# Kernel tuning notes

Measured on AMD Instinct MI355X. Metric: run time of the kernel, lower is better.

Reference implementation:

```python
import math
import jax, jax.numpy as jnp
from jax import lax

D_MODEL = 2048
BATCH = 2
SEQ = 4096
DEPTH = 4
DEC_BATCH = 1
DEC_SEQ = 8192

N_EVEN = (DEPTH + 1) // 2
N_ODD = DEPTH // 2
D_FF = 5632
NORM_EPS = 1e-6
HYENA_WIDTH = D_MODEL // 2
LRU_WIDTH = D_MODEL // 2
IN_EVEN = 3 * HYENA_WIDTH + 2 * LRU_WIDTH
HYENA_SHORT = 3
HYENA_EMB = 33
HYENA_BANDS = (HYENA_EMB - 1) // 2
HYENA_FILTER_ORDER = 64
HYENA_INNER = 2
HYENA_TARGET = 1e-2
HYENA_FAST = 0.3
HYENA_SLOW = 1.5
LRU_BLOCKS = 8
LRU_BLOCK = LRU_WIDTH // LRU_BLOCKS
LRU_CONV = 4
LRU_C = 8.0
ATT_HEADS = 16
ATT_HEAD_DIM = D_MODEL // (2 * ATT_HEADS)
ATT_V_DIM = 2 * ATT_HEAD_DIM
Q_BLOCK = 128
ROPE_THETA = 10000.0


def _rmsnorm(x, g):
    xf = x.astype(jnp.float32)
    y = xf * lax.rsqrt(jnp.mean(xf * xf, axis=-1, keepdims=True) + NORM_EPS)
    return (y * g.astype(jnp.float32)).astype(x.dtype)


def _swiglu(x, w1, w3, w2):
    return (jax.nn.silu(x @ w1) * (x @ w3)) @ w2


def _depthwise_conv(x, w, b, left):
    K = w.shape[0]
    L = x.shape[1]
    xp = jnp.pad(x, ((0, 0), (left, K - 1 - left), (0, 0)))
    y = b
    for j in range(K):
        y = y + xp[:, j:j + L] * w[j]
    return y


def _hyena_filter(L, w_in, b, w_hid, freq, w_out):
    f32 = jnp.float32
    pos = jnp.arange(L, dtype=f32)[:, None]
    t = pos / max(L - 1, 1)
    w = (2.0 * math.pi / L) * pos
    bands = jnp.linspace(1e-4, HYENA_BANDS - 1, HYENA_BANDS, dtype=f32)[None, :]
    z = jnp.concatenate([t, jnp.cos(bands * w), -jnp.sin(bands * w)], axis=-1)
    fr = freq.astype(f32)
    h = jnp.sin(fr * (z @ w_in.astype(f32) + b[0].astype(f32)))
    for j in range(HYENA_INNER):
        h = jnp.sin(fr * (h @ w_hid[j].astype(f32) + b[j + 1].astype(f32)))
    k = (h @ w_out.astype(f32)).reshape(L, 2, HYENA_WIDTH)
    deltas = jnp.abs(jnp.linspace(math.log(HYENA_TARGET) / HYENA_SLOW,
                                  math.log(HYENA_TARGET) / HYENA_FAST, HYENA_WIDTH, dtype=f32))
    decay = jnp.exp(-t * deltas[None, :])
    k = k * decay[:, None, :]
    return jnp.concatenate([k[:, 0], jnp.zeros((1, HYENA_WIDTH), f32), jnp.flip(k[1:, 1], axis=0)], axis=0)


def _fft_long_conv(u, k_two, bias):
    L = u.shape[1]
    uf = u.astype(jnp.float32)
    U = jnp.fft.rfft(uf, n=2 * L, axis=1)
    Kf = jnp.fft.rfft(k_two, n=2 * L, axis=0)
    y = jnp.fft.irfft(U * Kf[None], n=2 * L, axis=1)[:, :L]
    return (y + uf * bias.astype(jnp.float32)).astype(u.dtype)


def _hyena(p, conv_w, conv_b, f_w_in, f_b, f_w_hid, f_freq, f_w_out, h_bias):
    L = p.shape[1]
    uc = _depthwise_conv(p, conv_w, conv_b, (HYENA_SHORT - 1) // 2)
    x0 = uc[..., :HYENA_WIDTH]
    x1 = uc[..., HYENA_WIDTH:2 * HYENA_WIDTH]
    v = uc[..., 2 * HYENA_WIDTH:]
    k_two = _hyena_filter(L, f_w_in, f_b, f_w_hid, f_freq, f_w_out)
    return x0 * _fft_long_conv(v * x1, k_two, h_bias)


def _lin_combine(e1, e2):
    a1, b1 = e1
    a2, b2 = e2
    return a1 * a2, a2 * b1 + b2


def _rg_lru_direction(xb, wa, ba, wx, bx, lam, reverse):
    B, L, W = xb.shape
    f32 = jnp.float32
    xf = xb.astype(f32)
    xr = xf.reshape(B, L, LRU_BLOCKS, LRU_BLOCK)
    r = jax.nn.sigmoid(jnp.einsum('blnc,ncd->blnd', xr, wa.astype(f32)).reshape(B, L, W) + ba.astype(f32))
    i = jax.nn.sigmoid(jnp.einsum('blnc,ncd->blnd', xr, wx.astype(f32)).reshape(B, L, W) + bx.astype(f32))
    log_a = -LRU_C * r * jax.nn.softplus(-lam.astype(f32))
    a = jnp.exp(log_a)
    b = jnp.sqrt(-jnp.expm1(2.0 * log_a)) * (i * xf)
    _, h = lax.associative_scan(_lin_combine, (a, b), reverse=reverse, axis=1)
    return h


def _rg_lru_block(pg, pl, conv_w, conv_b, wa, ba, wx, bx, lam):
    gate = jax.nn.gelu(pg)
    xb = _depthwise_conv(pl, conv_w, conv_b, LRU_CONV // 2)
    h = (_rg_lru_direction(xb, wa[0], ba[0], wx[0], bx[0], lam[0], False)
         + _rg_lru_direction(xb, wa[1], ba[1], wx[1], bx[1], lam[1], True))
    return h.astype(pg.dtype) * gate


def _rope(L, dim, dtype):
    inv = ROPE_THETA ** (-jnp.arange(0, dim, 2, dtype=jnp.float32) / dim)
    ang = jnp.arange(L, dtype=jnp.float32)[:, None] * inv[None, :]
    ang = jnp.concatenate([ang, ang], axis=-1)
    return jnp.cos(ang).astype(dtype), jnp.sin(ang).astype(dtype)


def _apply_rope(x, cos, sin):
    half = x.shape[-1] // 2
    rot = jnp.concatenate([-x[..., half:], x[..., :half]], axis=-1)
    return x * cos + rot * sin


def _diff_attention(x, w_qkv, lam_vec, subln_g, w_o, lambda_init):
    B, L, _ = x.shape
    qkv = x @ w_qkv
    q = qkv[..., :D_MODEL].reshape(B, L, ATT_HEADS, 2, ATT_HEAD_DIM)
    k = qkv[..., D_MODEL:2 * D_MODEL].reshape(B, L, ATT_HEADS, 2, ATT_HEAD_DIM)
    v = qkv[..., 2 * D_MODEL:].reshape(B, L, ATT_HEADS, ATT_V_DIM)
    cos, sin = _rope(L, ATT_HEAD_DIM, x.dtype)
    cos = cos[None, :, None, None, :]
    sin = sin[None, :, None, None, :]
    q = _apply_rope(q, cos, sin) * (ATT_HEAD_DIM ** -0.5)
    k = _apply_rope(k, cos, sin)
    lv = lam_vec.astype(jnp.float32)
    lam = jnp.exp(jnp.sum(lv[0] * lv[1])) - jnp.exp(jnp.sum(lv[2] * lv[3])) + lambda_init
    nb = L // Q_BLOCK
    qb = jnp.moveaxis(q.reshape(B, nb, Q_BLOCK, ATT_HEADS, 2, ATT_HEAD_DIM), 1, 0)

    def block(qblk):
        s = jnp.einsum('bqhcd,bkhcd->bhcqk', qblk, k).astype(jnp.float32)
        p = jax.nn.softmax(s, axis=-1)
        a = p[:, :, 0] - lam * p[:, :, 1]
        return jnp.einsum('bhqk,bkhe->bqhe', a.astype(v.dtype), v)

    o = jnp.moveaxis(lax.map(block, qb), 0, 1).reshape(B, L, ATT_HEADS, ATT_V_DIM)
    o = _rmsnorm(o, subln_g) * (1.0 - lambda_init)
    return o.reshape(B, L, ATT_HEADS * ATT_V_DIM) @ w_o


def _trunk(x, ffn_norm, ffn_w1, ffn_w3, ffn_w2, mix_norm, final_norm,
           even_w_in, hyena_conv_w, hyena_conv_b, hyena_filt_w_in, hyena_filt_b, hyena_filt_w_hid,
           hyena_filt_freq, hyena_filt_w_out, hyena_bias, lru_conv_w, lru_conv_b, lru_wa, lru_ba,
           lru_wx, lru_bx, lru_lambda, even_w_out, attn_w_qkv, attn_lambda, attn_subln, attn_w_o):
    for i in range(DEPTH):
        x = x + 0.5 * _swiglu(_rmsnorm(x, ffn_norm[i, 0]), ffn_w1[i, 0], ffn_w3[i, 0], ffn_w2[i, 0])
        h = _rmsnorm(x, mix_norm[i])
        j = i // 2
        if i % 2 == 0:
            p = h @ even_w_in[j]
            ph = p[..., :3 * HYENA_WIDTH]
            pg = p[..., 3 * HYENA_WIDTH:3 * HYENA_WIDTH + LRU_WIDTH]
            pl = p[..., 3 * HYENA_WIDTH + LRU_WIDTH:]
            yh = _hyena(ph, hyena_conv_w[j], hyena_conv_b[j], hyena_filt_w_in[j], hyena_filt_b[j],
                        hyena_filt_w_hid[j], hyena_filt_freq[j], hyena_filt_w_out[j], hyena_bias[j])
            yl = _rg_lru_block(pg, pl, lru_conv_w[j], lru_conv_b[j], lru_wa[j], lru_ba[j],
                               lru_wx[j], lru_bx[j], lru_lambda[j])
            x = x + jnp.concatenate([yh, yl], axis=-1) @ even_w_out[j]
        else:
            lambda_init = 0.8 - 0.6 * math.exp(-0.3 * i)
            x = x + _diff_attention(h, attn_w_qkv[j], attn_lambda[j], attn_subln[j], attn_w_o[j], lambda_init)
        x = x + 0.5 * _swiglu(_rmsnorm(x, ffn_norm[i, 1]), ffn_w1[i, 1], ffn_w3[i, 1], ffn_w2[i, 1])
    return _rmsnorm(x, final_norm)


def setup_inputs(seed: int = 0) -> dict:
    key = jax.random.key(seed)
    ks = jax.random.split(key, 32)
    f32 = jnp.float32

    def nrm(k, shape, scale):
        return jax.random.normal(k, shape, f32) * scale

    def gain(k, shape):
        return 1.0 + 0.05 * jax.random.normal(k, shape, f32)

    u = jax.random.uniform(ks[22], (N_EVEN, 2, LRU_WIDTH), f32, 0.9, 0.999)
    a0 = u ** (1.0 / LRU_C)
    lru_lambda = jnp.log(a0) - jnp.log1p(-a0)
    return {
        "x_prompt": nrm(ks[0], (BATCH, SEQ, D_MODEL), 1.0),
        "x_sample": nrm(ks[1], (DEC_BATCH, DEC_SEQ, D_MODEL), 1.0),
        "ffn_norm": gain(ks[2], (DEPTH, 2, D_MODEL)),
        "ffn_w1": nrm(ks[3], (DEPTH, 2, D_MODEL, D_FF), D_MODEL ** -0.5),
        "ffn_w3": nrm(ks[4], (DEPTH, 2, D_MODEL, D_FF), D_MODEL ** -0.5),
        "ffn_w2": nrm(ks[5], (DEPTH, 2, D_FF, D_MODEL), D_FF ** -0.5),
        "mix_norm": gain(ks[6], (DEPTH, D_MODEL)),
        "final_norm": gain(ks[7], (D_MODEL,)),
        "even_w_in": nrm(ks[8], (N_EVEN, D_MODEL, IN_EVEN), D_MODEL ** -0.5),
        "hyena_conv_w": nrm(ks[9], (N_EVEN, HYENA_SHORT, 3 * HYENA_WIDTH), HYENA_SHORT ** -0.5),
        "hyena_conv_b": nrm(ks[10], (N_EVEN, 3 * HYENA_WIDTH), 0.02),
        "hyena_filt_w_in": nrm(ks[11], (N_EVEN, HYENA_EMB, HYENA_FILTER_ORDER), HYENA_EMB ** -0.5),
        "hyena_filt_b": nrm(ks[12], (N_EVEN, HYENA_INNER + 1, HYENA_FILTER_ORDER), 0.1),
        "hyena_filt_w_hid": nrm(ks[13], (N_EVEN, HYENA_INNER, HYENA_FILTER_ORDER, HYENA_FILTER_ORDER), HYENA_FILTER_ORDER ** -0.5),
        "hyena_filt_freq": gain(ks[14], (N_EVEN, HYENA_FILTER_ORDER)),
        "hyena_filt_w_out": nrm(ks[15], (N_EVEN, HYENA_FILTER_ORDER, 2 * HYENA_WIDTH), 0.1 * HYENA_FILTER_ORDER ** -0.5),
        "hyena_bias": nrm(ks[16], (N_EVEN, HYENA_WIDTH), 0.5),
        "lru_conv_w": nrm(ks[17], (N_EVEN, LRU_CONV, LRU_WIDTH), LRU_CONV ** -0.5),
        "lru_conv_b": nrm(ks[18], (N_EVEN, LRU_WIDTH), 0.02),
        "lru_wa": nrm(ks[19], (N_EVEN, 2, LRU_BLOCKS, LRU_BLOCK, LRU_BLOCK), LRU_BLOCK ** -0.5),
        "lru_ba": nrm(ks[20], (N_EVEN, 2, LRU_WIDTH), 0.02),
        "lru_wx": nrm(ks[21], (N_EVEN, 2, LRU_BLOCKS, LRU_BLOCK, LRU_BLOCK), LRU_BLOCK ** -0.5),
        "lru_bx": nrm(ks[23], (N_EVEN, 2, LRU_WIDTH), 0.02),
        "lru_lambda": lru_lambda,
        "even_w_out": nrm(ks[24], (N_EVEN, HYENA_WIDTH + LRU_WIDTH, D_MODEL), (HYENA_WIDTH + LRU_WIDTH) ** -0.5),
        "attn_w_qkv": nrm(ks[25], (N_ODD, D_MODEL, 3 * D_MODEL), D_MODEL ** -0.5),
        "attn_lambda": nrm(ks[26], (N_ODD, 4, ATT_HEAD_DIM), 0.1),
        "attn_subln": gain(ks[27], (N_ODD, ATT_V_DIM)),
# ... rest of the reference not shown
```

## Files before the change

kernel.hip:

```cpp
#ifdef CPU_TEST
#include <cmath>
#include <cstdint>
#include <cstddef>
#define HD inline
#else
#include <hip/hip_runtime.h>
#include <cstdio>
#include <cstdint>
#define HD __host__ __device__ __forceinline__
#endif

#if defined(CFG_SMALL)
constexpr int D_MODEL = 256, BATCH = 2, SEQ = 64, DEPTH = 4, DEC_SEQ = 128, D_FF = 512, ATT_HEADS = 2;
#elif defined(CFG_EMU)
constexpr int D_MODEL = 256, BATCH = 2, SEQ = 128, DEPTH = 4, DEC_SEQ = 256, D_FF = 512, ATT_HEADS = 2;
#else
constexpr int D_MODEL = 2048, BATCH = 2, SEQ = 4096, DEPTH = 4, DEC_SEQ = 8192, D_FF = 5632, ATT_HEADS = 16;
#endif
constexpr int M = BATCH * SEQ + DEC_SEQ;
constexpr int N_EVEN = (DEPTH + 1) / 2, N_ODD = DEPTH / 2;
constexpr int HW = D_MODEL / 2, LW = D_MODEL / 2, IN_EVEN = 3 * HW + 2 * LW;
constexpr int FO = 64, EMB = 33, BANDS = 16;
constexpr int LRU_BLOCKS = 8, LB = LW / LRU_BLOCKS;
constexpr int DH = D_MODEL / (2 * ATT_HEADS), DV = 2 * DH;
// ... 481 lines not shown
    const int t = wave_sgpr * 64 + lane;
    Frame F; F.lds = lds; F.tid = t; F.lane = lane; F.wave = wave_sgpr;
    int b = blockIdx.x; asm volatile("" : "+s"(b));
    F.bid = b; F.G = gridDim.x; F.gtid = b * NTHREADS + t; F.gsize = F.G * NTHREADS; F.gw = b * NWAVES + F.wave; F.ngw = F.G * NWAVES;
    return F;
}
typedef const Args __attribute__((address_space(4))) CArgs;
__device__ __forceinline__ const CArgs* opaque_args() { const CArgs* a = (const CArgs*)__builtin_amdgcn_kernarg_segment_ptr(); asm volatile("" : "+s"(a)); return a; }
__device__ __forceinline__ float wave_sum(float v, int lane) {
#pragma unroll
    for (int o = 1; o < 64; o <<= 1) v += __builtin_bit_cast(float, __builtin_amdgcn_ds_bpermute((lane ^ o) << 2, __builtin_bit_cast(int, v)));
    return v;
}
__device__ __forceinline__ void transpose_tile(const float* W, int ldn, int K, int k0, int n0, bf16* WT, int drow0, LAS float* scr, int lane, const float* gain) {
    float tv[32];
    const float* wp = W + (size_t)(k0 + (lane >> 5)) * ldn + n0 + (lane & 31);
#pragma unroll
    for (int i = 0; i < 32; ++i) tv[i] = wp[(size_t)(2 * i) * ldn];
#pragma unroll
    for (int i = 0; i < 32; ++i) scr[(2 * i + (lane >> 5)) * 33 + (lane & 31)] = tv[i];
    LDS_WAIT(); asm volatile("" ::: "memory");
    const int c = lane & 7;
    float gk[8];
#pragma unroll
    for (int e = 0; e < 8; ++e) gk[e] = gain ? gain[k0 + 8 * c + e] : 1.0f;
#pragma unroll
    for (int j = 0; j < 4; ++j) { const int n = (lane >> 3) + 8 * j; const LAS float* s = scr + (8 * c) * 33 + n;
        v4u o; o.x = pk2(s[0 * 33] * gk[0], s[1 * 33] * gk[1]); o.y = pk2(s[2 * 33] * gk[2], s[3 * 33] * gk[3]); o.z = pk2(s[4 * 33] * gk[4], s[5 * 33] * gk[5]); o.w = pk2(s[6 * 33] * gk[6], s[7 * 33] * gk[7]);
        *(v4u*)(WT + (size_t)(drow0 + n) * K + k0 + 8 * c) = o; }
    LDS_WAIT(); asm volatile("" ::: "memory");
}
__device__ __forceinline__ void rms_row_to_bf16(const float* xrow, const float* g, bf16* orow, int lane) {
    const f32x4* xr = (const f32x4*)xrow + lane; const f32x4* gr = (const f32x4*)g + lane;
    f32x4 v[8]; float s = 0.f;
#pragma unroll
    for (int j = 0; j < 8; ++j) { v[j] = xr[64 * j]; s += (v[j].x * v[j].x + v[j].y * v[j].y) + (v[j].z * v[j].z + v[j].w * v[j].w); }
    const float rstd = 1.f / sqrtf(wave_sum(s, lane) * (1.f / D_MODEL) + NORM_EPS);
    unsigned long long* o8 = (unsigned long long*)orow + lane;
#pragma unroll
    for (int j = 0; j < 8; ++j) { const f32x4 gg = gr[64 * j];
        o8[64 * j] = (unsigned long long)pk2(v[j].x * rstd * gg.x, v[j].y * rstd * gg.y) | ((unsigned long long)pk2(v[j].z * rstd * gg.z, v[j].w * rstd * gg.w) << 32); }
}
__device__ __forceinline__ void rms_row_inplace_f32(float* xrow, const float* g, int lane) {
    f32x4* xr = (f32x4*)xrow + lane; const f32x4* gr = (const f32x4*)g + lane;
    f32x4 v[8]; float s = 0.f;
#pragma unroll
    for (int j = 0; j < 8; ++j) { v[j] = xr[64 * j]; s += (v[j].x * v[j].x + v[j].y * v[j].y) + (v[j].z * v[j].z + v[j].w * v[j].w); }
    const float rstd = 1.f / sqrtf(wave_sum(s, lane) * (1.f / D_MODEL) + NORM_EPS);
#pragma unroll
    for (int j = 0; j < 8; ++j) { const f32x4 gg = gr[64 * j]; xr[64 * j] = (f32x4){v[j].x * rstd * gg.x, v[j].y * rstd * gg.y, v[j].z * rstd * gg.z, v[j].w * rstd * gg.w}; }
}
static_assert(D_MODEL == 2048, "row helpers assume 2048-wide rows");

__device__ __forceinline__ void filter_chain_item(const CArgs& a, LAS float* hrow, int i) {
    const int q = i % FO, tt = (i / FO) % FILT_T, j = i / (FO * FILT_T);
    const float fq = a.in[14][j * FO + q];
    float h;
    {
      int L, pos; filt_pos(tt, L, pos);
      const float fp = (float)pos, tn = fp / (float)(L - 1 > 1 ? L - 1 : 1), wv = (6.283185307179586f / (float)L) * fp;
      const int e = q <= BANDS ? q - 1 : q - 1 - BANDS; const float band = 1e-4f + (float)e * ((float)(BANDS - 1) - 1e-4f) / (float)(BANDS - 1);
      float z = tn;
      if (q >= 1 && q <= BANDS) z = cosf(band * wv); else if (q > BANDS && q <= 2 * BANDS) z = -sinf(band * wv);
      LAS float* zrow = hrow + FO; zrow[q] = z;
      const float* w_in = a.in[11] + j * EMB * FO + q;
      float acc = a.in[12][j * 3 * FO + q];
#pragma unroll
      for (int k = 0; k < EMB; ++k) acc += zrow[k] * w_in[k * FO];
      h = sinf(fq * acc); }
#pragma unroll 1
    for (int layer = 0; layer < 2; ++layer) { const float* w = a.in[13] + (size_t)(j * 2 + layer) * FO * FO + q;
        hrow[q] = h;
        float acc = a.in[12][j * 3 * FO + (layer + 1) * FO + q];
#pragma unroll 8
        for (int r = 0; r < FO; ++r) acc += hrow[r] * w[r * FO];
        h = sinf(fq * acc); }
    ((float*)(a.ws + WS_FH) + (size_t)2 * N_EVEN * FILT_T * FO)[i] = h;
}
__device__ __forceinline__ void phase_prologue0(const Frame& F, const CArgs& a) {
    LAS float* scr = (LAS float*)(F.lds + RING_OFF + F.wave * 16384);
    unsigned char* ws = a.ws;
    constexpr int KT = D_MODEL / 64;
    constexpr int I_UP = KT * (UP_N / 32), I_DN = (D_FF / 64) * (D_MODEL / 32), I_EIN = KT * (IN_EVEN / 32), I_SQ = KT * (D_MODEL / 32), I_QKV = KT * (QKV_N / 32);
    constexpr int T_UP = 8 * I_UP, T_DN = 8 * I_DN, T_EIN = 2 * I_EIN, T_SQ = 2 * I_SQ, T_QKV = 2 * I_QKV;
    constexpr int NITEMS = T_UP + T_DN + T_EIN + T_SQ + T_QKV + T_SQ;
    LAS float* hrow = (LAS float*)(F.lds + RING_OFF + F.wave * 16384 + 12288);
    constexpr int FN = N_EVEN * FILT_T * FO; int fi = F.gtid, cnt = 0;
    for (int it = F.gw; it < NITEMS; it += F.ngw) {
        if (cnt++ % 6 == 0 && fi < FN) { filter_chain_item(a, hrow, fi); fi += F.gsize; }
        int r = it;
        if (r < T_UP) { const int mi = r / I_UP, q = r % I_UP, nblk = UP_N / 32, kb = q / nblk, nb = q % nblk, dn0 = 32 * nb;
            int which, col; up_row_src(dn0, which, col);
            const float* W = (which ? a.in[4] : a.in[3]) + (size_t)mi * D_MODEL * D_FF;
            transpose_tile(W, D_FF, D_MODEL, 64 * kb, col, (bf16*)(ws + WS_WUP + (size_t)mi * UP_BYTES), dn0, scr, F.lane, a.in[2] + (size_t)mi * D_MODEL); continue; }
        r -= T_UP;
        if (r < T_DN) { const int mi = r / I_DN, q = r % I_DN, nblk = D_MODEL / 32, kb = q / nblk, nb = q % nblk;
            transpose_tile(a.in[5] + (size_t)mi * D_FF * D_MODEL, D_MODEL, D_FF, 64 * kb, 32 * nb, (bf16*)(ws + WS_WDN + (size_t)mi * DN_BYTES), 32 * nb, scr, F.lane, nullptr); continue; }
        r -= T_DN;
        if (r < T_EIN) { const int mi = r / I_EIN, q = r % I_EIN, nblk = IN_EVEN / 32, kb = q / nblk, nb = q % nblk;
            transpose_tile(a.in[8] + (size_t)mi * D_MODEL * IN_EVEN, IN_EVEN, D_MODEL, 64 * kb, 32 * nb, (bf16*)(ws + WS_WEIN + (size_t)mi * EIN_BYTES), 32 * nb, scr, F.lane, a.in[6] + (size_t)(2 * mi) * D_MODEL); continue; }
        r -= T_EIN;
        if (r < T_SQ) { const int mi = r / I_SQ, q = r % I_SQ, nblk = D_MODEL / 32, kb = q / nblk, nb = q % nblk;
            transpose_tile(a.in[24] + (size_t)mi * D_MODEL * D_MODEL, D_MODEL, D_MODEL, 64 * kb, 32 * nb, (bf16*)(ws + WS_WEOUT + (size_t)mi * SQ_BYTES), 32 * nb, scr, F.lane, nullptr); continue; }
        r -= T_SQ;
        if (r < T_QKV) { const int mi = r / I_QKV, q = r % I_QKV, nblk = QKV_N / 32, kb = q / nblk, nb = q % nblk;
            transpose_tile(a.in[25] + (size_t)mi * D_MODEL * QKV_N, QKV_N, D_MODEL, 64 * kb, qkv_row_src(32 * nb), (bf16*)(ws + WS_WQKV + (size_t)mi * QKVW_BYTES), 32 * nb, scr, F.lane, a.in[6] + (size_t)(2 * mi + 1) * D_MODEL); continue; }
        r -= T_QKV;
        { const int mi = r / I_SQ, q = r % I_SQ, nblk = D_MODEL / 32, kb = q / nblk, nb = q % nblk;
            transpose_tile(a.in[28] + (size_t)mi * D_MODEL * D_MODEL, D_MODEL, D_MODEL, 64 * kb, 32 * nb, (bf16*)(ws + WS_WWO + (size_t)mi * SQ_BYTES), 32 * nb, scr, F.lane, nullptr); }
    }
    for (int i = F.gtid; i < N_EVEN * 2 * LW; i += F.gsize) ((float*)(ws + WS_NSP))[i] = -8.0f * softplusf_(-a.in[23][i]);
    { bf16* xb = (bf16*)(ws + WS_H); unsigned long long* rs0 = (unsigned long long*)(ws + WS_ROWSS);
      for (int m = F.gw; m < M; m += F.ngw) { const float* src = m < BATCH * SEQ ? a.in[0] + (size_t)m * D_MODEL : a.in[1] + (size_t)(m - BATCH * SEQ) * D_MODEL;
          const f32x4* xr = (const f32x4*)src + F.lane; f32x4* o = (f32x4*)(a.out + (size_t)m * D_MODEL) + F.lane; unsigned long long* o8 = (unsigned long long*)(xb + (size_t)m * D_MODEL) + F.lane; float s = 0.f;
#pragma unroll
          for (int j = 0; j < 8; ++j) { const f32x4 v = xr[64 * j]; o[64 * j] = v; s += (v.x * v.x + v.y * v.y) + (v.z * v.z + v.w * v.w); o8[64 * j] = (unsigned long long)pk2(v.x, v.y) | ((unsigned long long)pk2(v.z, v.w) << 32); }
          s = wave_sum(s, F.lane); if (F.lane == 0) rs0[m] = (unsigned long long)(s * 16777216.0f); } }
    { float* tab = (float*)(ws + WS_ROPE);
      for (int i = F.gtid; i < DEC_SEQ * (DH / 2); i += F.gsize) { const int d = i % (DH / 2), t = i / (DH / 2); const float inv = powf(10000.0f, -(float)(2 * d) / (float)DH), ang = (float)t * inv; tab[2 * i] = cosf(ang); tab[2 * i + 1] = sinf(ang); } }
    { bf16* lwt = (bf16*)(ws + WS_LWT);
      for (int i = F.gtid; i < (int)(N_EVEN * LWT_LAYER); i += F.gsize) { const int cc = i % LB, d = (i / LB) % LB, n = (i / (LB * LB)) % LRU_BLOCKS, ty = (i / (LB * LB * LRU_BLOCKS)) % 2, dir = (i / (LB * LB * LRU_BLOCKS * 2)) % 2, j = i / (LB * LB * LRU_BLOCKS * 4);
          lwt[i] = (bf16)f2bf((ty ? a.in[21] : a.in[19])[((((size_t)j * 2 + dir) * LRU_BLOCKS + n) * LB + cc) * LB + d]); } }
    for (; fi < FN; fi += F.gsize) filter_chain_item(a, hrow, fi);
}
__device__ __forceinline__ void phase_filter_hidden(const Frame& F, const CArgs& a, int layer) {
    const float* src = (const float*)(a.ws + WS_FH) + (size_t)layer * N_EVEN * FILT_T * FO; float* dst = (float*)(a.ws + WS_FH) + (size_t)(layer + 1) * N_EVEN * FILT_T * FO;
    for (int i = F.gtid; i < N_EVEN * FILT_T * FO; i += F.gsize) { const int q = i % FO, j = i / (FO * FILT_T);
        dst[i] = el_filt_hid(src + (size_t)(i / FO) * FO, a.in[13] + (size_t)(j * 2 + layer) * FO * FO, a.in[12] + j * 3 * FO + (layer + 1) * FO, a.in[14] + j * FO, q); }
}
__device__ __forceinline__ void phase_norm(const Frame& F, const float* x, const float* g, bf16* h) {
    for (int m = F.gw; m < M; m += F.ngw) rms_row_to_bf16(x + (size_t)m * D_MODEL, g, h + (size_t)m * D_MODEL, F.lane);
}
#ifdef CPU_EMU
#define LAS
#define DEVFN inline
typedef short bf16x8 __attribute__((ext_vector_type(8)));
typedef short s16x4 __attribute__((ext_vector_type(4)));
typedef float f32x16 __attribute__((ext_vector_type(16)));
typedef unsigned u32x4 __attribute__((ext_vector_type(4)));
#define MFMA32(a, b, c) emu::mfma32(a, b, c)
#define MFMA16F32(a, b, c) emu::mfma16f32(a, b, c)
#define LDS_TR16(p) emu::tr16(p)
#define BPERM(i, v) emu::bpermute(i, v)
#define SYNC() emu::bsync()
#define ANY(p) emu::any(p)
#define CVTPK(lo, hi) emu::cvt_pk_bf16(lo, hi)
#define EXP2(x) exp2f(x)
#define RCP(x) (1.0f / (x))
#define UNIFORM(x) (x)
#define OPAQUE_V(x) ((void)0)
#define GLDS16(gp, lp) memcpy((unsigned char*)(lp) + 16 * emu::lane, (const void*)(gp), 16)
#define WAITV(n) ((void)0)
#define BAR_RAW() emu::bsync()
#else
#define DEVFN __device__ __forceinline__
typedef short bf16x8 __attribute__((ext_vector_type(8)));
typedef short s16x4 __attribute__((ext_vector_type(4)));
typedef float f32x16 __attribute__((ext_vector_type(16)));
typedef unsigned u32x4 __attribute__((ext_vector_type(4)));
#define MFMA32(a, b, c) __builtin_amdgcn_mfma_f32_32x32x16_bf16(a, b, c, 0, 0, 0)
#define MFMA16F32(a, b, c) __builtin_amdgcn_mfma_f32_16x16x4f32(a, b, c, 0, 0, 0)
#define LDS_TR16(p) __builtin_amdgcn_ds_read_tr16_b64_v4i16((LAS s16x4*)(p))
#define BPERM(i, v) __builtin_amdgcn_ds_bpermute(i, v)
#define SYNC() __syncthreads()
#define ANY(p) (__builtin_amdgcn_ballot_w64(p) != 0ull)
typedef __bf16 bf16x2_t __attribute__((ext_vector_type(2)));
typedef float f32x2_t __attribute__((ext_vector_type(2)));
DEVFN unsigned cvt_pk_visible(float lo, float hi) { const f32x2_t v = {lo, hi}; return __builtin_bit_cast(unsigned, __builtin_convertvector(v, bf16x2_t)); }
#define CVTPK(lo, hi) cvt_pk_visible(lo, hi)
#define EXP2(x) __builtin_amdgcn_exp2f(x)
#define RCP(x) __builtin_amdgcn_rcpf(x)
#define UNIFORM(x) __builtin_amdgcn_readfirstlane(x)
#define OPAQUE_V(x) asm volatile("" : "+v"(x))
DEVFN void glds16_asm(const void* gsrc, unsigned lds_dst) { unsigned keep;
    asm volatile("s_mov_b32 %0, m0\n\ts_mov_b32 m0, %2\n\ts_nop 0\n\tglobal_load_lds_dwordx4 %1, off\n\ts_mov_b32 m0, %0" : "=&s"(keep) : "v"(gsrc), "s"(lds_dst) : "memory"); }
#define GLDS16(gp, lp) glds16_asm((const void*)(gp), (unsigned)__builtin_amdgcn_readfirstlane((int)(unsigned)(size_t)(lp)))
#define WAITV(n) asm volatile("s_waitcnt vmcnt(" #n ")" ::: "memory")
#define BAR_RAW() do { asm volatile("s_waitcnt lgkmcnt(0)" ::: "memory"); __builtin_amdgcn_s_barrier(); asm volatile("" ::: "memory"); } while (0)
#endif
DEVFN float bperm_f(int byte_idx, float v) { return __builtin_bit_cast(float, BPERM(byte_idx, __builtin_bit_cast(int, v))); }
DEVFN unsigned off_b(unsigned row, unsigned ch) { return 256u * row + 16u * (ch ^ (((row & 3) << 2) | ((row >> 2) & 3))); }

constexpr int AT_QROWS = 128, AT_KT = 64;
#ifndef AT_SHIFT_THR
#define AT_SHIFT_THR 60.f
#endif
DEVFN void attn_phase(LAS unsigned char* lds, const bf16* qkv, bf16* Y, const float* subln, const unsigned* kmax2  , float lam, float omli, int tid, int bid, int G) {
    const int lane = tid & 63, wave = UNIFORM(tid >> 6), comp = wave & 1, grp = wave >> 2, qg = wave >> 1, h5 = lane >> 5, l31 = lane & 31;
    constexpr int NQB = M / AT_QROWS, NU = NQB * ATT_HEADS;
    const unsigned blk = (lane >> 4) & 1, qq = (lane & 15) >> 2, pp = lane & 3;
    unsigned vb8[2][4];
#pragma unroll
    for (int t8 = 0; t8 < 2; ++t8)
#pragma unroll
        for (int eb = 0; eb < 4; ++eb) vb8[t8][eb] = off_b(4 * h5 + qq + 8 * t8, 4 * eb + 2 * blk + (pp >> 1)) + 8 * (pp & 1);
    for (int un = bid; un < NU; un += G) {
        const int head = un % ATT_HEADS, qblk = un / ATT_HEADS, m0 = qblk * AT_QROWS;
        const int row0 = m0 < BATCH * SEQ ? (m0 / SEQ) * SEQ : BATCH * SEQ, len = m0 < BATCH * SEQ ? SEQ : DEC_SEQ, ntiles = len / AT_KT;
        const int myrow = m0 + 32 * qg + l31;
        bf16x8 qf[4];
#pragma unroll
        for (int ks = 0; ks < 4; ++ks) qf[ks] = *(const bf16x8*)(qkv + (size_t)myrow * QKV_N + (head * 2 + comp) * DH + 16 * ks + 8 * h5);
        f32x16 O[4];
#pragma unroll
        for (int eb = 0; eb < 4; ++eb)
#pragma unroll
            for (int r = 0; r < 16; ++r) O[eb][r] = 0.f;
        unsigned goff[2];
#pragma unroll
        for (int jq = 0; jq < 2; ++jq) { const int q = 2 * wave + jq, prow = 4 * q + (lane >> 4), pch = (lane & 15) ^ ((((lane >> 4) & 3) << 2) | (q & 3)); goff[jq] = (unsigned)((prow * QKV_N + pch * 8) * 2); }
        const unsigned char* gkb = (const unsigned char*)(qkv + (size_t)row0 * QKV_N + D_MODEL + head * 2 * DH);
        const unsigned char* gvb = (const unsigned char*)(qkv + (size_t)row0 * QKV_N + 2 * D_MODEL + head * DV);
#define AT_DMA(tile) do { const size_t tb_ = (size_t)(tile) * AT_KT * QKV_N * 2; LAS unsigned char* sl_ = lds + (unsigned)((tile) & 3) * 32768u + (unsigned)wave * 2048u; \
            GLDS16(gkb + tb_ + goff[0], sl_); GLDS16(gkb + tb_ + goff[1], sl_ + 1024); GLDS16(gvb + tb_ + goff[0], sl_ + 16384); GLDS16(gvb + tb_ + goff[1], sl_ + 16384 + 1024); } while (0)
        AT_DMA(0);
        if (ntiles > 1) AT_DMA(1);
        float lrun = 0.f; f32x16 Cneg;
        { float qs2 = 0.f;
#pragma unroll
          for (int ks = 0; ks < 4; ++ks)
#pragma unroll
              for (int e = 0; e < 8; ++e) { const float qv = bf2f((unsigned)(unsigned short)qf[ks][e]); qs2 += qv * qv; }
          qs2 += bperm_f((lane ^ 32) << 2, qs2);
          const int sq = m0 < BATCH * SEQ ? m0 / SEQ : BATCH; const float km2 = __builtin_bit_cast(float, kmax2[sq * 2 * ATT_HEADS + head * 2 + comp]);
          const float mneg = -sqrtf(qs2 * km2) * 1.01f;
#pragma unroll
          for (int r = 0; r < 16; ++r) Cneg[r] = mneg; }
        if (ntiles > 1) { WAITV(4); } else { WAITV(0); }
        BAR_RAW();
        unsigned pk[2][8];
#define AT_LOADV(dst, g) do { _Pragma("unroll") for (int eb = 0; eb < 4; ++eb) { dst[2 * eb] = LDS_TR16(vp_[0][eb] + 4096 * (g)); dst[2 * eb + 1] = LDS_TR16(vp_[1][eb] + 4096 * (g)); } } while (0)
#define AT_MMA4(src, g) do { const u32x4 pw = (u32x4){pk[(g) >> 1][4 * ((g) & 1)], pk[(g) >> 1][4 * ((g) & 1) + 1], pk[(g) >> 1][4 * ((g) & 1) + 2], pk[(g) >> 1][4 * ((g) & 1) + 3]}; const bf16x8 pf = __builtin_bit_cast(bf16x8, pw); \
                _Pragma("unroll") for (int eb = 0; eb < 4; ++eb) { const bf16x8 vf = __builtin_shufflevector(src[2 * eb], src[2 * eb + 1], 0, 1, 2, 3, 4, 5, 6, 7); \
                    O[eb] = MFMA32(vf, pf, O[eb]); } } while (0)
#define AT_PV(slot) do { const LAS unsigned char* Vb_ = lds + (unsigned)(slot) * 32768u + 16384u; s16x4 va[8], vb[8]; const LAS unsigned char* vp_[2][4]; \
            _Pragma("unroll") for (int t8 = 0; t8 < 2; ++t8) _Pragma("unroll") for (int eb = 0; eb < 4; ++eb) vp_[t8][eb] = Vb_ + vb8[t8][eb];     \
            AT_LOADV(va, 0); AT_LOADV(vb, 1); AT_MMA4(va, 0); AT_LOADV(va, 2); AT_MMA4(vb, 1); AT_LOADV(vb, 3); AT_MMA4(va, 2); AT_MMA4(vb, 3); } while (0)
#define AT_TILELOOP(C0_) \
        for (int t = 0; t < ntiles; ++t) { \
            const bool more = t + 2 < ntiles; \
            if (more) AT_DMA(t + 2); \
            if (grp == 1 && t > 0) AT_PV((t - 1) & 3); \
            const LAS unsigned char* Kb = lds + (unsigned)(t & 3) * 32768u; \
            f32x16 S[2]; bf16x8 kfr[2][4]; \
        _Pragma("unroll") \
            for (int kb = 0; kb < 2; ++kb) \
        _Pragma("unroll") \
                for (int ks = 0; ks < 4; ++ks) kfr[kb][ks] = *(const LAS bf16x8*)(Kb + off_b(32 * kb + l31, 8 * comp + 2 * ks + h5)); \
        _Pragma("unroll") \
            for (int kb = 0; kb < 2; ++kb) S[kb] = MFMA32(kfr[kb][0], qf[0], C0_); \
        _Pragma("unroll") \
            for (int ks = 1; ks < 4; ++ks) \
        _Pragma("unroll") \
                for (int kb = 0; kb < 2; ++kb) S[kb] = MFMA32(kfr[kb][ks], qf[ks], S[kb]); \
            float psum = 0.f; \
        _Pragma("unroll") \
            for (int kb = 0; kb < 2; ++kb) \
        _Pragma("unroll") \
                for (int i = 0; i < 8; ++i) { const float p0 = EXP2(S[kb][2 * i]), p1 = EXP2(S[kb][2 * i + 1]); psum += p0 + p1; pk[kb][i] = CVTPK(p0, p1); } \
            lrun += psum; \
            if (grp == 0) AT_PV(t & 3); \
            if (more) WAITV(4); else WAITV(0); \
            BAR_RAW(); \
        }
        { const f32x16 Z16 = {0.f, 0.f, 0.f, 0.f, 0.f, 0.f, 0.f, 0.f, 0.f, 0.f, 0.f, 0.f, 0.f, 0.f, 0.f, 0.f};
          if (ANY(Cneg[0] < -(AT_SHIFT_THR))) { AT_TILELOOP(Cneg) } else { AT_TILELOOP(Z16) } }
#undef AT_TILELOOP
        if (grp == 1) AT_PV((ntiles - 1) & 3);
        SYNC();
#undef AT_LOADV
#undef AT_MMA4
#undef AT_PV
#undef AT_DMA
        const float ltot = lrun + bperm_f((lane ^ 32) << 2, lrun), inv = RCP(ltot);
        LAS float* xch = (LAS float*)(lds + qg * 16384);
        if (comp == 1) {
#pragma unroll
            for (int eb = 0; eb < 4; ++eb)
#pragma unroll
                for (int r = 0; r < 16; ++r) xch[(eb * 16 + r) * 64 + lane] = O[eb][r] * inv;
        }
// ... 466 lines not shown
          const float delta = fabsf(la + (lb - la) * (float)(c0 + chl) / (float)(HW - 1)), inv = 1.0f / (float)(L - 1 > 1 ? L - 1 : 1);
#pragma unroll
          for (int sb = 0; sb < 2; ++sb) { const int posl = 32 * pbw + 16 * sb + 4 * l4; unsigned short e[4];
#pragma unroll
              for (int r = 0; r < 4; ++r) { const int pos = pos0 + posl + r; e[r] = (unsigned short)f2bf(pos < L ? acc[sb][r] * expf(-((float)pos * inv) * delta) : 0.f); }
              *(LAS unsigned*)(tile + chl * 72 + posl) = (unsigned)e[0] | ((unsigned)e[1] << 16); *(LAS unsigned*)(tile + chl * 72 + posl + 2) = (unsigned)e[2] | ((unsigned)e[3] << 16); } }
        SYNC();
        { const int c = tid >> 3, pc = tid & 7; bf16* fl = jj ? fl1 : fl0; bf16* f = big ? fl + (size_t)(c0 + c) * 2 * DEC_SEQ : fl + (size_t)HW * 2 * DEC_SEQ + (size_t)(c0 + c) * 2 * SEQ;
          unsigned short e[8];
          if (dir == 0) {
#pragma unroll
              for (int i = 0; i < 8; ++i) e[i] = tile[c * 72 + 63 - 8 * pc - i];
              *(u32x4*)(f + L - 64 - pos0 + 8 * pc) = (u32x4){(unsigned)e[0] | ((unsigned)e[1] << 16), (unsigned)e[2] | ((unsigned)e[3] << 16), (unsigned)e[4] | ((unsigned)e[5] << 16), (unsigned)e[6] | ((unsigned)e[7] << 16)};
          } else {
#pragma unroll
              for (int i = 0; i < 8; ++i) e[i] = tile[c * 72 + 8 * pc + i];
              *(u32x4*)(f + L - 1 + pos0 + 8 * pc) = (u32x4){(unsigned)e[0] | ((unsigned)e[1] << 16), (unsigned)e[2] | ((unsigned)e[3] << 16), (unsigned)e[4] | ((unsigned)e[5] << 16), (unsigned)e[6] | ((unsigned)e[7] << 16)};
          } }
        SYNC();
    }
#undef FX_LOADH
}
namespace pg8 {
struct EpiQKVRopeWs {
    static constexpr bool PERM = true, AFTER_DRAIN = false;
    unsigned char* ws; int ninst, jodd;
    __device__ __forceinline__ void operator()(const f32x4 (&acc)[2][2][4][2], const Unit& u, int wr, int wc, int fr, int fq) const {
        const EpiQKVRope e{(bf16_t*)(ws + WS_G), QKV_N, (const pg8::rowss_t*)(ws + WS_ROWSS) + (size_t)ninst * M, (const float*)(ws + WS_ROPE), 0.125f * 1.4426950408889634f, (unsigned*)(ws + WS_KMAX) + (size_t)jodd * KMAX_LAYER};
        e(acc, u, wr, wc, fr, fq);
    }
};
}
__device__ __forceinline__ int probe_reps(int n) { asm volatile("" : "+s"(n)); return n; }
__global__ void __launch_bounds__(NTHREADS, 2) enc_fwd(Args args) {
    extern __shared__ __attribute__((aligned(16))) unsigned char lds[];
    LAS unsigned char* const L = (LAS unsigned char*)lds;
    volatile LAS unsigned* MISC = (volatile LAS unsigned*)(L + MISC_OFF);
    for (int u = threadIdx.x; u < (LDS_BYTES - LDSCTL_OFF) / 4; u += NTHREADS) ((LAS unsigned*)(L + LDSCTL_OFF))[u] = 0u;
    __syncthreads();
    XcdBarrier bar = xcd_barrier_post((unsigned*)(args.ws + WS_CTL) + CW_BAR, MISC + 8);
    const int lo = args.ph_lo, hi = args.ph_hi;
    const int wave0 = __builtin_amdgcn_readfirstlane((int)threadIdx.x >> 6);
#define PHASE(k) if (lo <= (k) && (k) < hi)
#define ENTER() const Frame F = make_frame(L, wave0); const CArgs* const ap = opaque_args(); const CArgs& A = *ap; unsigned char* const ws = A.ws; float* const X = A.out; \
    bf16* const H = (bf16*)(ws + WS_H); bf16* const Gb = (bf16*)(ws + WS_G); bf16* const Y = (bf16*)(ws + WS_Y); (void)F; (void)X; (void)H; (void)Gb; (void)Y
#define SEAM(k) do { if ((k) + 1 < hi) xcd_barrier(bar); } while (0)
#ifdef PROBE_TAG
#define REP(tag) for (int rep_ = 0, nrep_ = (PROBE_TAG == (tag)) ? probe_reps(2) : 1; rep_ < nrep_; ++rep_)
#else
#define REP(tag)
#endif

    PHASE(PH_PRO0) { ENTER(); REP(1) phase_prologue0(F, A); SEAM(PH_PRO0); }
    PHASE(PH_PRO3) { ENTER();
        REP(13) filter_expand_phase(F.lds + RING_OFF, (const float*)(ws + WS_FH) + (size_t)2 * N_EVEN * FILT_T * FO, A.in[15], (bf16*)(ws + ws_filt(0)), (bf16*)(ws + ws_filt(1)), F.tid, F.bid, F.G);
        SEAM(PH_PRO3); }

    for (int l = 0; l < DEPTH; ++l) {
        const int pb = PH_LAYER0 + l * PH_PER_LAYER, j = l >> 1;
        PHASE(pb + 1) { ENTER(); const pg8::rowss_t* rss = (const pg8::rowss_t*)(ws + WS_ROWSS) + (size_t)(3 * l + 0) * M; pg8::Gemm g{H, (const bf16*)(ws + WS_WUP + (size_t)(l * 2 + 0) * UP_BYTES), M, UP_N, D_MODEL}; pg8::StaticOrder S; S.init(M, UP_N, F.G, F.bid);
            pg8::EpiSwiGLUNorm E{Gb, D_FF, rss}; REP(2) pg8::gemm_phase<pg8::EpiSwiGLUNorm, pg8::StaticOrder, true, true>(F.lds + RING_OFF, g, S, E, F.tid); SEAM(pb + 1); }
        PHASE(pb + 2) { ENTER(); pg8::Gemm g{Gb, (const bf16*)(ws + WS_WDN + (size_t)(l * 2 + 0) * DN_BYTES), M, D_MODEL, D_FF}; pg8::StaticOrder S; S.init(M, D_MODEL, F.G, F.bid);
            pg8::EpiResidNorm E{X, H, (pg8::rowss_t*)(ws + WS_ROWSS) + (size_t)(3 * l + 1) * M, D_MODEL, 0.5f}; pg8::gemm_phase<pg8::EpiResidNorm, pg8::StaticOrder, false, true, true, false>(F.lds + RING_OFF, g, S, E, F.tid); SEAM(pb + 2); }
        if (!(l & 1)) {
            PHASE(pb + 4) { ENTER(); pg8::Gemm g{H, (const bf16*)(ws + WS_WEIN + (size_t)j * EIN_BYTES), M, IN_EVEN, D_MODEL}; pg8::StaticOrder S; S.init(M, IN_EVEN, F.G, F.bid);
                pg8::EpiBf16Norm E{Gb, IN_EVEN, (const pg8::rowss_t*)(ws + WS_ROWSS) + (size_t)(3 * l + 1) * M}; REP(10) pg8::gemm_phase<pg8::EpiBf16Norm, pg8::StaticOrder, true, true>(F.lds + RING_OFF, g, S, E, F.tid); SEAM(pb + 4); }
            PHASE(pb + 5) { ENTER();
                REP(9) hyena_pre_phase(F.lds + RING_OFF, Gb, A.in[9] + (size_t)j * 9 * HW, A.in[10] + (size_t)j * 3 * HW, (bf16*)(ws + WS_UT), (bf16*)(ws + WS_X0T), F.tid, F.bid, F.G);
                REP(8) lru_pass<1>(F.lds + RING_OFF, Gb, A.in[17] + (size_t)j * 4 * LW, A.in[18] + (size_t)j * LW, (const bf16*)(ws + WS_LWT) + (size_t)j * LWT_LAYER,
                            A.in[20] + (size_t)j * 2 * LW, A.in[22] + (size_t)j * 2 * LW, (const float*)(ws + WS_NSP) + (size_t)j * 2 * LW, (float*)(ws + WS_AGG), (const float*)(ws + WS_CARRY), Y, F.tid, F.bid, F.G);
                SEAM(pb + 5); }
            PHASE(pb + 6) { ENTER();
                for (int i = F.gtid; i < 2 * (BATCH + 1) * LW; i += F.gsize) lru_carry_item((const float*)(ws + WS_AGG), (float*)(ws + WS_CARRY), i);
                REP(4) hyena_conv_phase(F.lds + RING_OFF, (const bf16*)(ws + ws_filt(j)), (const bf16*)(ws + ws_filt(j) + F8_BYTES), (const bf16*)(ws + WS_UT), (const bf16*)(ws + WS_X0T), (bf16*)(ws + WS_YT), A.in[16] + (size_t)j * HW, F.tid, F.bid, F.G);
                SEAM(pb + 6); }
            PHASE(pb + 7) { ENTER();
                REP(11) lru_pass<2>(F.lds + RING_OFF, Gb, A.in[17] + (size_t)j * 4 * LW, A.in[18] + (size_t)j * LW, (const bf16*)(ws + WS_LWT) + (size_t)j * LWT_LAYER,
                            A.in[20] + (size_t)j * 2 * LW, A.in[22] + (size_t)j * 2 * LW, (const float*)(ws + WS_NSP) + (size_t)j * 2 * LW, (float*)(ws + WS_AGG), (const float*)(ws + WS_CARRY), Y, F.tid, F.bid, F.G);
                REP(12) hyena_post_phase(F.lds + RING_OFF, (const bf16*)(ws + WS_YT), Y, F.tid, F.bid, F.G);
                SEAM(pb + 7); }
            PHASE(pb + 11) { ENTER(); pg8::Gemm g{Y, (const bf16*)(ws + WS_WEOUT + (size_t)j * SQ_BYTES), M, D_MODEL, D_MODEL}; pg8::StaticOrder S; S.init(M, D_MODEL, F.G, F.bid);
                pg8::EpiResidNorm E{X, H, (pg8::rowss_t*)(ws + WS_ROWSS) + (size_t)(3 * l + 2) * M, D_MODEL, 1.0f}; pg8::gemm_phase<pg8::EpiResidNorm, pg8::StaticOrder, false, true>(F.lds + RING_OFF, g, S, E, F.tid); SEAM(pb + 11); }
        } else {
            PHASE(pb + 4) { ENTER(); pg8::Gemm g{H, (const bf16*)(ws + WS_WQKV + (size_t)j * QKVW_BYTES), M, QKV_N, D_MODEL}; pg8::StaticOrder S; S.init(M, QKV_N, F.G, F.bid);
                pg8::EpiQKVRopeWs E{ws, 3 * l + 1, j}; REP(10) pg8::gemm_phase<pg8::EpiQKVRopeWs, pg8::StaticOrder, true, true>(F.lds + RING_OFF, g, S, E, F.tid); SEAM(pb + 4); }
            PHASE(pb + 6) { ENTER();
                const float lam = attn_lambda_of(A.in[26] + (size_t)j * 4 * DH, l), omli = 1.0f - lambda_init_of(l);
                REP(3) attn_phase(F.lds + RING_OFF, Gb, Y, A.in[27] + (size_t)j * DV, (const unsigned*)(ws + WS_KMAX) + (size_t)j * KMAX_LAYER, lam, omli, F.tid, F.bid, F.G);
                SEAM(pb + 6); }
            PHASE(pb + 11) { ENTER(); pg8::Gemm g{Y, (const bf16*)(ws + WS_WWO + (size_t)j * SQ_BYTES), M, D_MODEL, D_MODEL}; pg8::StaticOrder S; S.init(M, D_MODEL, F.G, F.bid);
                pg8::EpiResidNorm E{X, H, (pg8::rowss_t*)(ws + WS_ROWSS) + (size_t)(3 * l + 2) * M, D_MODEL, 1.0f}; pg8::gemm_phase<pg8::EpiResidNorm, pg8::StaticOrder, false, true>(F.lds + RING_OFF, g, S, E, F.tid); SEAM(pb + 11); }
        }
        PHASE(pb + 13) { ENTER(); const pg8::rowss_t* rss = (const pg8::rowss_t*)(ws + WS_ROWSS) + (size_t)(3 * l + 2) * M; pg8::Gemm g{H, (const bf16*)(ws + WS_WUP + (size_t)(l * 2 + 1) * UP_BYTES), M, UP_N, D_MODEL}; pg8::StaticOrder S; S.init(M, UP_N, F.G, F.bid);
            pg8::EpiSwiGLUNorm E{Gb, D_FF, rss}; REP(2) pg8::gemm_phase<pg8::EpiSwiGLUNorm, pg8::StaticOrder, true, true>(F.lds + RING_OFF, g, S, E, F.tid); SEAM(pb + 13); }
        PHASE(pb + 14) { ENTER(); pg8::Gemm g{Gb, (const bf16*)(ws + WS_WDN + (size_t)(l * 2 + 1) * DN_BYTES), M, D_MODEL, D_FF}; pg8::StaticOrder S; S.init(M, D_MODEL, F.G, F.bid);
            pg8::EpiResidNorm E{X, H, (pg8::rowss_t*)(ws + WS_ROWSS) + (size_t)(3 * l + 3) * M, D_MODEL, 0.5f}; pg8::gemm_phase<pg8::EpiResidNorm, pg8::StaticOrder, false, true, true, false>(F.lds + RING_OFF, g, S, E, F.tid); SEAM(pb + 14); }
    }
    PHASE(PH_FINAL) { ENTER();
        const pg8::rowss_t* rss = (const pg8::rowss_t*)(ws + WS_ROWSS) + (size_t)(3 * DEPTH) * M; const f32x4* gr = (const f32x4*)A.in[7];
        for (int i = F.gtid; i < M * (D_MODEL / 4); i += F.gsize) { const int m = i / (D_MODEL / 4), c4 = i % (D_MODEL / 4); const float rs = 1.0f / sqrtf((float)rss[m] * (1.0f / (pg8::ROWSS_SCALE * D_MODEL)) + NORM_EPS);
            f32x4* xp = (f32x4*)X + i; const f32x4 v = *xp, gg = gr[c4]; *xp = (f32x4){v.x * rs * gg.x, v.y * rs * gg.y, v.z * rs * gg.z, v.w * rs * gg.w}; } }
#undef PHASE
#undef ENTER
#undef SEAM
}

#ifndef MK_PER_PHASE
#define MK_PER_PHASE 0
#endif
extern "C" void kernel_launch(void* const* d_in, const int* in_sizes, int n_in, void* d_out, int out_size, void* d_ws, size_t ws_size, hipStream_t stream) {
    static int grid = 0;
    if (grid == 0) {
        if (n_in != 29 || out_size != M * D_MODEL || ws_size < WS_END) { fprintf(stderr, "kernel_launch: built for 29 inputs, %d outputs, >= %zu bytes of workspace; got n_in %d, out %d, ws %zu; nothing launched\n", M * D_MODEL, (size_t)WS_END, n_in, out_size, ws_size); grid = -1; return; }
        int dev = 0, cus = 0, per_cu = 0;
        if (hipGetDevice(&dev) != hipSuccess || hipDeviceGetAttribute(&cus, hipDeviceAttributeMultiprocessorCount, dev) != hipSuccess) { grid = -1; return; }
        if (hipFuncSetAttribute((const void*)enc_fwd, hipFuncAttributeMaxDynamicSharedMemorySize, LDS_BYTES) != hipSuccess) { fprintf(stderr, "kernel_launch: hipFuncSetAttribute failed\n"); grid = -1; return; }
        if (hipOccupancyMaxActiveBlocksPerMultiprocessor(&per_cu, (const void*)enc_fwd, NTHREADS, LDS_BYTES) != hipSuccess || per_cu < 1) fprintf(stderr, "kernel_launch: occupancy query reports %d workgroups per CU\n", per_cu);
        (void)hipGetLastError();
        grid = cus;
    }
    if (grid < 0) return;
    if (hipMemsetAsync((char*)d_ws + WS_CTL, 0, ZERO_BYTES, stream) != hipSuccess) return;
    Args a{};
    for (int i = 0; i < 29; ++i) a.in[i] = (const float*)d_in[i];
    a.out = (float*)d_out; a.ws = (unsigned char*)d_ws;
#if MK_PER_PHASE
    for (int k = 0; k < NPHASES; ++k) { if (!phase_exists(k)) continue; a.ph_lo = k; a.ph_hi = k + 1; hipLaunchKernelGGL(enc_fwd, dim3(grid), dim3(NTHREADS), LDS_BYTES, stream, a); }
#else
    a.ph_lo = 0; a.ph_hi = NPHASES; hipLaunchKernelGGL(enc_fwd, dim3(grid), dim3(NTHREADS), LDS_BYTES, stream, a);
#endif
}
#endif
```

Measured before the change: 14.05 ms.

## Split filter chain into separate phases, batch row loads, reorder attention prologue

```diff
diff --git a/kernel.hip b/kernel.hip
--- a/kernel.hip
+++ b/kernel.hip
@@ -557,31 +557,6 @@
 }
 static_assert(D_MODEL == 2048, "row helpers assume 2048-wide rows");
 
-__device__ __forceinline__ void filter_chain_item(const CArgs& a, LAS float* hrow, int i) {
-    const int q = i % FO, tt = (i / FO) % FILT_T, j = i / (FO * FILT_T);
-    const float fq = a.in[14][j * FO + q];
-    float h;
-    {
-      int L, pos; filt_pos(tt, L, pos);
-      const float fp = (float)pos, tn = fp / (float)(L - 1 > 1 ? L - 1 : 1), wv = (6.283185307179586f / (float)L) * fp;
-      const int e = q <= BANDS ? q - 1 : q - 1 - BANDS; const float band = 1e-4f + (float)e * ((float)(BANDS - 1) - 1e-4f) / (float)(BANDS - 1);
-      float z = tn;
-      if (q >= 1 && q <= BANDS) z = cosf(band * wv); else if (q > BANDS && q <= 2 * BANDS) z = -sinf(band * wv);
-      LAS float* zrow = hrow + FO; zrow[q] = z;
-      const float* w_in = a.in[11] + j * EMB * FO + q;
-      float acc = a.in[12][j * 3 * FO + q];
-#pragma unroll
-      for (int k = 0; k < EMB; ++k) acc += zrow[k] * w_in[k * FO];
-      h = sinf(fq * acc); }
-#pragma unroll 1
-    for (int layer = 0; layer < 2; ++layer) { const float* w = a.in[13] + (size_t)(j * 2 + layer) * FO * FO + q;
-        hrow[q] = h;
-        float acc = a.in[12][j * 3 * FO + (layer + 1) * FO + q];
-#pragma unroll 8
-        for (int r = 0; r < FO; ++r) acc += hrow[r] * w[r * FO];
-        h = sinf(fq * acc); }
-    ((float*)(a.ws + WS_FH) + (size_t)2 * N_EVEN * FILT_T * FO)[i] = h;
-}
 __device__ __forceinline__ void phase_prologue0(const Frame& F, const CArgs& a) {
     LAS float* scr = (LAS float*)(F.lds + RING_OFF + F.wave * 16384);
     unsigned char* ws = a.ws;
@@ -589,10 +564,7 @@
     constexpr int I_UP = KT * (UP_N / 32), I_DN = (D_FF / 64) * (D_MODEL / 32), I_EIN = KT * (IN_EVEN / 32), I_SQ = KT * (D_MODEL / 32), I_QKV = KT * (QKV_N / 32);
     constexpr int T_UP = 8 * I_UP, T_DN = 8 * I_DN, T_EIN = 2 * I_EIN, T_SQ = 2 * I_SQ, T_QKV = 2 * I_QKV;
     constexpr int NITEMS = T_UP + T_DN + T_EIN + T_SQ + T_QKV + T_SQ;
-    LAS float* hrow = (LAS float*)(F.lds + RING_OFF + F.wave * 16384 + 12288);
-    constexpr int FN = N_EVEN * FILT_T * FO; int fi = F.gtid, cnt = 0;
     for (int it = F.gw; it < NITEMS; it += F.ngw) {
-        if (cnt++ % 6 == 0 && fi < FN) { filter_chain_item(a, hrow, fi); fi += F.gsize; }
         int r = it;
         if (r < T_UP) { const int mi = r / I_UP, q = r % I_UP, nblk = UP_N / 32, kb = q / nblk, nb = q % nblk, dn0 = 32 * nb;
             int which, col; up_row_src(dn0, which, col);
@@ -618,15 +590,20 @@
     { bf16* xb = (bf16*)(ws + WS_H); unsigned long long* rs0 = (unsigned long long*)(ws + WS_ROWSS);
       for (int m = F.gw; m < M; m += F.ngw) { const float* src = m < BATCH * SEQ ? a.in[0] + (size_t)m * D_MODEL : a.in[1] + (size_t)(m - BATCH * SEQ) * D_MODEL;
           const f32x4* xr = (const f32x4*)src + F.lane; f32x4* o = (f32x4*)(a.out + (size_t)m * D_MODEL) + F.lane; unsigned long long* o8 = (unsigned long long*)(xb + (size_t)m * D_MODEL) + F.lane; float s = 0.f;
-#pragma unroll
-          for (int j = 0; j < 8; ++j) { const f32x4 v = xr[64 * j]; o[64 * j] = v; s += (v.x * v.x + v.y * v.y) + (v.z * v.z + v.w * v.w); o8[64 * j] = (unsigned long long)pk2(v.x, v.y) | ((unsigned long long)pk2(v.z, v.w) << 32); }
+          f32x4 vv[8];
+#pragma unroll
+          for (int j = 0; j < 8; ++j) vv[j] = xr[64 * j];
+#pragma unroll
+          for (int j = 0; j < 8; ++j) { const f32x4 v = vv[j]; o[64 * j] = v; s += (v.x * v.x + v.y * v.y) + (v.z * v.z + v.w * v.w); o8[64 * j] = (unsigned long long)pk2(v.x, v.y) | ((unsigned long long)pk2(v.z, v.w) << 32); }
           s = wave_sum(s, F.lane); if (F.lane == 0) rs0[m] = (unsigned long long)(s * 16777216.0f); } }
     { float* tab = (float*)(ws + WS_ROPE);
       for (int i = F.gtid; i < DEC_SEQ * (DH / 2); i += F.gsize) { const int d = i % (DH / 2), t = i / (DH / 2); const float inv = powf(10000.0f, -(float)(2 * d) / (float)DH), ang = (float)t * inv; tab[2 * i] = cosf(ang); tab[2 * i + 1] = sinf(ang); } }
     { bf16* lwt = (bf16*)(ws + WS_LWT);
       for (int i = F.gtid; i < (int)(N_EVEN * LWT_LAYER); i += F.gsize) { const int cc = i % LB, d = (i / LB) % LB, n = (i / (LB * LB)) % LRU_BLOCKS, ty = (i / (LB * LB * LRU_BLOCKS)) % 2, dir = (i / (LB * LB * LRU_BLOCKS * 2)) % 2, j = i / (LB * LB * LRU_BLOCKS * 4);
           lwt[i] = (bf16)f2bf((ty ? a.in[21] : a.in[19])[((((size_t)j * 2 + dir) * LRU_BLOCKS + n) * LB + cc) * LB + d]); } }
-    for (; fi < FN; fi += F.gsize) filter_chain_item(a, hrow, fi);
+    { float* fh = (float*)(ws + WS_FH);
+      for (int i = F.gtid; i < N_EVEN * FILT_T * FO; i += F.gsize) { const int q = i % FO, tt = (i / FO) % FILT_T, j = i / (FO * FILT_T);
+          fh[i] = el_filt_h0(a.in[11] + j * EMB * FO, a.in[12] + j * 3 * FO, a.in[14] + j * FO, tt, q); } }
 }
 __device__ __forceinline__ void phase_filter_hidden(const Frame& F, const CArgs& a, int layer) {
     const float* src = (const float*)(a.ws + WS_FH) + (size_t)layer * N_EVEN * FILT_T * FO; float* dst = (float*)(a.ws + WS_FH) + (size_t)(layer + 1) * N_EVEN * FILT_T * FO;
@@ -711,6 +688,17 @@
         for (int eb = 0; eb < 4; ++eb)
 #pragma unroll
             for (int r = 0; r < 16; ++r) O[eb][r] = 0.f;
+        float lrun = 0.f; f32x16 Cneg;
+        { float qs2 = 0.f;
+#pragma unroll
+          for (int ks = 0; ks < 4; ++ks)
+#pragma unroll
+              for (int e = 0; e < 8; ++e) { const float qv = bf2f((unsigned)(unsigned short)qf[ks][e]); qs2 += qv * qv; }
+          qs2 += bperm_f((lane ^ 32) << 2, qs2);
+          const int sq = m0 < BATCH * SEQ ? m0 / SEQ : BATCH; const float km2 = __builtin_bit_cast(float, kmax2[sq * 2 * ATT_HEADS + head * 2 + comp]);
+          const float mneg = -sqrtf(qs2 * km2) * 1.01f;
+#pragma unroll
+          for (int r = 0; r < 16; ++r) Cneg[r] = mneg; }
         unsigned goff[2];
 #pragma unroll
         for (int jq = 0; jq < 2; ++jq) { const int q = 2 * wave + jq, prow = 4 * q + (lane >> 4), pch = (lane & 15) ^ ((((lane >> 4) & 3) << 2) | (q & 3)); goff[jq] = (unsigned)((prow * QKV_N + pch * 8) * 2); }
@@ -719,19 +707,7 @@
 #define AT_DMA(tile) do { const size_t tb_ = (size_t)(tile) * AT_KT * QKV_N * 2; LAS unsigned char* sl_ = lds + (unsigned)((tile) & 3) * 32768u + (unsigned)wave * 2048u; \
             GLDS16(gkb + tb_ + goff[0], sl_); GLDS16(gkb + tb_ + goff[1], sl_ + 1024); GLDS16(gvb + tb_ + goff[0], sl_ + 16384); GLDS16(gvb + tb_ + goff[1], sl_ + 16384 + 1024); } while (0)
         AT_DMA(0);
-        if (ntiles > 1) AT_DMA(1);
-        float lrun = 0.f; f32x16 Cneg;
-        { float qs2 = 0.f;
-#pragma unroll
-          for (int ks = 0; ks < 4; ++ks)
-#pragma unroll
-              for (int e = 0; e < 8; ++e) { const float qv = bf2f((unsigned)(unsigned short)qf[ks][e]); qs2 += qv * qv; }
-          qs2 += bperm_f((lane ^ 32) << 2, qs2);
-          const int sq = m0 < BATCH * SEQ ? m0 / SEQ : BATCH; const float km2 = __builtin_bit_cast(float, kmax2[sq * 2 * ATT_HEADS + head * 2 + comp]);
-          const float mneg = -sqrtf(qs2 * km2) * 1.01f;
-#pragma unroll
-          for (int r = 0; r < 16; ++r) Cneg[r] = mneg; }
-        if (ntiles > 1) { WAITV(4); } else { WAITV(0); }
+        if (ntiles > 1) { AT_DMA(1); WAITV(4); } else { WAITV(0); }
         BAR_RAW();
         unsigned pk[2][8];
 #define AT_LOADV(dst, g) do { _Pragma("unroll") for (int eb = 0; eb < 4; ++eb) { dst[2 * eb] = LDS_TR16(vp_[0][eb] + 4096 * (g)); dst[2 * eb + 1] = LDS_TR16(vp_[1][eb] + 4096 * (g)); } } while (0)
@@ -1304,6 +1280,8 @@
 #endif
 
     PHASE(PH_PRO0) { ENTER(); REP(1) phase_prologue0(F, A); SEAM(PH_PRO0); }
+    PHASE(PH_PRO1) { ENTER(); REP(14) phase_filter_hidden(F, A, 0); SEAM(PH_PRO1); }
+    PHASE(PH_PRO2) { ENTER(); phase_filter_hidden(F, A, 1); SEAM(PH_PRO2); }
     PHASE(PH_PRO3) { ENTER();
         REP(13) filter_expand_phase(F.lds + RING_OFF, (const float*)(ws + WS_FH) + (size_t)2 * N_EVEN * FILT_T * FO, A.in[15], (bf16*)(ws + ws_filt(0)), (bf16*)(ws + ws_filt(1)), F.tid, F.bid, F.G);
         SEAM(PH_PRO3); }
@@ -1350,8 +1328,12 @@
     }
     PHASE(PH_FINAL) { ENTER();
         const pg8::rowss_t* rss = (const pg8::rowss_t*)(ws + WS_ROWSS) + (size_t)(3 * DEPTH) * M; const f32x4* gr = (const f32x4*)A.in[7];
-        for (int i = F.gtid; i < M * (D_MODEL / 4); i += F.gsize) { const int m = i / (D_MODEL / 4), c4 = i % (D_MODEL / 4); const float rs = 1.0f / sqrtf((float)rss[m] * (1.0f / (pg8::ROWSS_SCALE * D_MODEL)) + NORM_EPS);
-            f32x4* xp = (f32x4*)X + i; const f32x4 v = *xp, gg = gr[c4]; *xp = (f32x4){v.x * rs * gg.x, v.y * rs * gg.y, v.z * rs * gg.z, v.w * rs * gg.w}; } }
+        for (int m = F.gw; m < M; m += F.ngw) { const float rs = 1.0f / sqrtf((float)rss[m] * (1.0f / (pg8::ROWSS_SCALE * D_MODEL)) + NORM_EPS);
+            f32x4* xp = (f32x4*)(X + (size_t)m * D_MODEL) + F.lane; f32x4 v[8], gg[8];
+#pragma unroll
+            for (int j = 0; j < 8; ++j) { v[j] = xp[64 * j]; gg[j] = gr[F.lane + 64 * j]; }
+#pragma unroll
+            for (int j = 0; j < 8; ++j) xp[64 * j] = (f32x4){v[j].x * rs * gg[j].x, v[j].y * rs * gg[j].y, v[j].z * rs * gg[j].z, v[j].w * rs * gg[j].w}; } }
 #undef PHASE
 #undef ENTER
 #undef SEAM
```

Result: no change. 13.97 ms, median of 2 (-0.6%).
